# Kernel tuning notes

Measured on AMD Instinct MI355X. Metric: run time of the kernel, lower is better.

Reference implementation:

```python
"""One inference step of a 2-layer hybrid diffusion / flow-matching backbone.

Layer pattern (interleaved, M = 2 token mixers, each widened with a SiLU gate
path Mamba-block style, so each layer is a single adaLN-modulated sub-layer):
  layer 0: Fourier token mixer (FNet-style real 2-D DFT over (positions, group channels),
           4 channel groups), gated, output projection
  layer 1: windowed grouped-query attention (+-128 tokens) with learned per-head sink
           logit, QK-norm, 2-D axial rotary on latent tokens, gated, output projection

Context (un-noised prefix, modulated by c_ctx) reads only context; latent tokens read
their latent neighbourhood plus all context keys in one softmax (attention layer);
the Fourier mixer treats context and latent as two separate sequences.

Inputs:
  x_prompt   (BATCH, SEQ, D_MODEL)              context tokens of new requests
  x_sample   (DEC_BATCH, DEC_SEQ, D_MODEL)      noisy latent tokens (grid, GRID_W wide)
  cache_k_l1 (DEC_BATCH, PAST_LEN, N_KV_HEADS, HEAD_DIM)  cached context keys, layer 1
  cache_v_l1 (DEC_BATCH, PAST_LEN, N_KV_HEADS, HEAD_DIM)  cached context values, layer 1
  c          (DEC_BATCH, D_MODEL)               conditioning vector of latent requests
  c_ctx      (D_MODEL,)                         learned conditioning vector for context
  + per-layer weights.
Output tuple:
  (y_prompt (BATCH, SEQ, D_MODEL),
   y_sample (DEC_BATCH, DEC_SEQ, D_MODEL),
   new_k_l1 (BATCH, SEQ, N_KV_HEADS, HEAD_DIM),
   new_v_l1 (BATCH, SEQ, N_KV_HEADS, HEAD_DIM))
"""
import jax, jax.numpy as jnp
from jax import lax

D_MODEL = 1024
BATCH = 16
SEQ = 256
DEPTH = 2
DEC_BATCH = 2
DEC_SEQ = 1024
PAST_LEN = 256

GRID_W = 64
N_MIXERS = 2
BRANCH_WIDTH = D_MODEL
N_FOURIER_GROUPS = 4
HEAD_DIM = 64
N_HEADS = BRANCH_WIDTH // HEAD_DIM
N_KV_HEADS = 4
GQA_GROUP = N_HEADS // N_KV_HEADS
KV_WIDTH = N_KV_HEADS * HEAD_DIM
WINDOW = 128
BLOCK = 128
ROPE_THETA = 10000.0
EPS = 1e-6
NEG_INF = -1e30


def rms_norm(x, w):
    xf = x.astype(jnp.float32)
    y = xf * lax.rsqrt(jnp.mean(xf * xf, axis=-1, keepdims=True) + EPS)
    return (y * w.astype(jnp.float32)).astype(x.dtype)


def modulation(cond, w_mod, b_mod):
    m = jax.nn.silu(cond) @ w_mod + b_mod
    shift, scale, gate = jnp.split(m[:, None, :], 3, axis=-1)
    return shift, scale, gate


def modulated_norm(x, cond, norm_w, w_mod, b_mod):
    shift, scale, gate = modulation(cond, w_mod, b_mod)
    return rms_norm(x, norm_w) * (1 + scale) + shift, gate


def fourier_mix(u):
    b, s, e = u.shape
    ug = u.astype(jnp.float32).reshape(b, s, N_FOURIER_GROUPS, e // N_FOURIER_GROUPS)
    f = jnp.fft.fft2(ug, axes=(1, 3), norm="ortho")
    return jnp.real(f).reshape(b, s, e).astype(u.dtype)


def fourier_layer(x, cond, norm_w, w_mod, b_mod, w_in, w_out):
    h, gate = modulated_norm(x, cond, norm_w, w_mod, b_mod)
    u, z = jnp.split(h @ w_in, 2, axis=-1)
    y = fourier_mix(u) * jax.nn.silu(z)
    return x + gate * (y @ w_out)


def attn_project(h, w_in, q_norm_w, k_norm_w):
    b, s, _ = h.shape
    q, k, v, z = jnp.split(h @ w_in, [BRANCH_WIDTH, BRANCH_WIDTH + KV_WIDTH,
                                      BRANCH_WIDTH + 2 * KV_WIDTH], axis=-1)
    q = rms_norm(q.reshape(b, s, N_KV_HEADS, GQA_GROUP, HEAD_DIM), q_norm_w)
    k = rms_norm(k.reshape(b, s, N_KV_HEADS, HEAD_DIM), k_norm_w)
    v = v.reshape(b, s, N_KV_HEADS, HEAD_DIM)
    return q, k, v, z


def axial_rope_tables(s):
    rows = s // GRID_W
    row = jnp.repeat(jnp.arange(rows, dtype=jnp.float32), GRID_W)
    col = jnp.tile(jnp.arange(GRID_W, dtype=jnp.float32), rows)
    n_freq = HEAD_DIM // 4
    inv = ROPE_THETA ** (-jnp.arange(n_freq, dtype=jnp.float32) / n_freq)
    ang = jnp.concatenate([row[:, None] * inv, col[:, None] * inv], axis=-1)
    return jnp.cos(ang), jnp.sin(ang)


def apply_rope(x, cos, sin):
    shp = (cos.shape[0],) + (1,) * (x.ndim - 3) + (cos.shape[1],)
    c, s_ = cos.reshape(shp), sin.reshape(shp)
    xf = x.astype(jnp.float32)
    x1, x2 = jnp.split(xf, 2, axis=-1)
    return jnp.concatenate([x1 * c - x2 * s_, x1 * s_ + x2 * c], axis=-1).astype(x.dtype)


def sink_softmax(scores, sink):
    s_col = jnp.broadcast_to(sink.astype(jnp.float32).reshape(N_KV_HEADS, GQA_GROUP, 1, 1),
                             scores.shape[:-1] + (1,))
    p = jax.nn.softmax(jnp.concatenate([scores, s_col], axis=-1), axis=-1)
    return p[..., :-1]


def context_attention(q, k, v, sink):
    b, s = q.shape[:2]
    nq = s // BLOCK
    scale = HEAD_DIM ** -0.5
    qb = jnp.moveaxis(q.reshape(b, nq, BLOCK, N_KV_HEADS, GQA_GROUP, HEAD_DIM), 1, 0)
    kf, vf = k.astype(jnp.float32), v.astype(jnp.float32)

    def one_block(qi):
        sc = jnp.einsum("bqkgd,bjkd->bkgqj", qi.astype(jnp.float32), kf) * scale
        p = sink_softmax(sc, sink)
        return jnp.einsum("bkgqj,bjkd->bqkgd", p, vf)

    o = lax.map(one_block, qb)
    return jnp.moveaxis(o, 0, 1).reshape(b, s, BRANCH_WIDTH).astype(q.dtype)


def latent_attention(q, k, v, k_ctx, v_ctx, sink):
    b, s = q.shape[:2]
    nb = s // BLOCK
    scale = HEAD_DIM ** -0.5
    pad = ((0, 0), (BLOCK, BLOCK), (0, 0), (0, 0))
    kp = jnp.pad(k.astype(jnp.float32), pad).reshape(b, nb + 2, BLOCK, N_KV_HEADS, HEAD_DIM)
    vp = jnp.pad(v.astype(jnp.float32), pad).reshape(b, nb + 2, BLOCK, N_KV_HEADS, HEAD_DIM)
    kb = jnp.concatenate([kp[:, :-2], kp[:, 1:-1], kp[:, 2:]], axis=2)
    vb = jnp.concatenate([vp[:, :-2], vp[:, 1:-1], vp[:, 2:]], axis=2)
    qb = q.astype(jnp.float32).reshape(b, nb, BLOCK, N_KV_HEADS, GQA_GROUP, HEAD_DIM)
    kc, vc = k_ctx.astype(jnp.float32), v_ctx.astype(jnp.float32)

    s_loc = jnp.einsum("bnqkgd,bnjkd->bnkgqj", qb, kb) * scale
    n_i = jnp.arange(nb)[:, None, None]
    q_i = jnp.arange(BLOCK)[None, :, None]
    k_j = jnp.arange(3 * BLOCK)[None, None, :]
    kpos = n_i * BLOCK + k_j - BLOCK
    qpos = n_i * BLOCK + q_i
    valid = (jnp.abs(kpos - qpos) <= WINDOW) & (kpos >= 0) & (kpos < s)
    s_loc = jnp.where(valid[None, :, None, None], s_loc, NEG_INF)
    s_ctx = jnp.einsum("bnqkgd,bjkd->bnkgqj", qb, kc) * scale

    p = sink_softmax(jnp.concatenate([s_loc, s_ctx], axis=-1), sink)
    p_loc, p_ctx = p[..., :3 * BLOCK], p[..., 3 * BLOCK:]
    o = (jnp.einsum("bnkgqj,bnjkd->bnqkgd", p_loc, vb)
         + jnp.einsum("bnkgqj,bjkd->bnqkgd", p_ctx, vc))
    return o.reshape(b, s, BRANCH_WIDTH).astype(q.dtype)


def attn_layer_context(x, cond, norm_w, w_mod, b_mod, w_in, q_norm_w, k_norm_w, sink, w_out):
    h, gate = modulated_norm(x, cond, norm_w, w_mod, b_mod)
    q, k, v, z = attn_project(h, w_in, q_norm_w, k_norm_w)
    o = context_attention(q, k, v, sink)
    return x + gate * ((o * jax.nn.silu(z)) @ w_out), k, v


def attn_layer_latent(x, cond, k_ctx, v_ctx, norm_w, w_mod, b_mod, w_in, q_norm_w, k_norm_w,
                      sink, w_out):
    h, gate = modulated_norm(x, cond, norm_w, w_mod, b_mod)
    q, k, v, z = attn_project(h, w_in, q_norm_w, k_norm_w)
    cos, sin = axial_rope_tables(x.shape[1])
    q, k = apply_rope(q, cos, sin), apply_rope(k, cos, sin)
    o = latent_attention(q, k, v, k_ctx, v_ctx, sink)
    return x + gate * ((o * jax.nn.silu(z)) @ w_out)


def setup_inputs(seed: int = 0) -> dict:
    key = jax.random.key(seed)
    ks = jax.random.split(key, 24)
    f32 = jnp.float32
    D, E = D_MODEL, BRANCH_WIDTH
    nrm = lambda k, shape, s: jax.random.normal(k, shape, f32) * s
    return {
        "x_prompt": nrm(ks[0], (BATCH, SEQ, D), 1.0),
        "x_sample": nrm(ks[1], (DEC_BATCH, DEC_SEQ, D), 1.0),
        "cache_k_l1": nrm(ks[2], (DEC_BATCH, PAST_LEN, N_KV_HEADS, HEAD_DIM), 1.0),
        "cache_v_l1": nrm(ks[3], (DEC_BATCH, PAST_LEN, N_KV_HEADS, HEAD_DIM), 1.0),
        "c": nrm(ks[4], (DEC_BATCH, D), 1.0),
        "c_ctx": nrm(ks[5], (D,), 1.0),
        "norm_w_l0": 1.0 + nrm(ks[6], (D,), 0.02),
        "w_mod_l0": nrm(ks[7], (D, 3 * D), 0.5 * D ** -0.5),
        "b_mod_l0": nrm(ks[8], (3 * D,), 0.02),
        "w_in_l0": nrm(ks[9], (D, 2 * E), D ** -0.5),
        "w_out_l0": nrm(ks[10], (E, D), E ** -0.5),
        "norm_w_l1": 1.0 + nrm(ks[11], (D,), 0.02),
        "w_mod_l1": nrm(ks[12], (D, 3 * D), 0.5 * D ** -0.5),
        "b_mod_l1": nrm(ks[13], (3 * D,), 0.02),
        "w_in_l1": nrm(ks[14], (D, 2 * E + 2 * KV_WIDTH), D ** -0.5),
        "q_norm_w_l1": 1.0 + nrm(ks[15], (HEAD_DIM,), 0.02),
        "k_norm_w_l1": 1.0 + nrm(ks[16], (HEAD_DIM,), 0.02),
        "sink_l1": nrm(ks[17], (N_HEADS,), 0.5),
        "w_out_l1": nrm(ks[18], (E, D), E ** -0.5),
    }


def reference(x_prompt, x_sample, cache_k_l1, cache_v_l1, c, c_ctx,
              norm_w_l0, w_mod_l0, b_mod_l0, w_in_l0, w_out_l0,
              norm_w_l1, w_mod_l1, b_mod_l1, w_in_l1, q_norm_w_l1, k_norm_w_l1, sink_l1,
              w_out_l1):
    fourier_params = (norm_w_l0, w_mod_l0, b_mod_l0, w_in_l0, w_out_l0)
    attn_params = (norm_w_l1, w_mod_l1, b_mod_l1, w_in_l1, q_norm_w_l1, k_norm_w_l1, sink_l1,
                   w_out_l1)
    layer_params = (fourier_params, attn_params)
    cond_ctx = c_ctx[None, :]
    xp, xs = x_prompt, x_sample
    new_k_l1, new_v_l1 = None, None
    for i in range(DEPTH):
        p = layer_params[i]
        if i % N_MIXERS == 0:
            xp = fourier_layer(xp, cond_ctx, *p)
            xs = fourier_layer(xs, c, *p)
        else:
            xp, new_k_l1, new_v_l1 = attn_layer_context(xp, cond_ctx, *p)
            xs = attn_layer_latent(xs, c, cache_k_l1, cache_v_l1, *p)
    return (xp, xs, new_k_l1, new_v_l1)
```

## Files before the change

kernel.hip:

```cpp
#include <hip/hip_runtime.h>
#include <hip/hip_cooperative_groups.h>
#include <stdint.h>
#include <cstdio>
namespace cg = cooperative_groups;

#ifndef SINGLE_LAUNCH
#define SINGLE_LAUNCH 1
#endif

typedef unsigned short bf16_t;
typedef short bf16x8 __attribute__((ext_vector_type(8)));
typedef float f32x16 __attribute__((ext_vector_type(16)));
typedef float f32x4 __attribute__((ext_vector_type(4)));
typedef unsigned u32x4 __attribute__((ext_vector_type(4)));
typedef unsigned u32x2 __attribute__((ext_vector_type(2)));
#define DEVI __device__ __forceinline__

constexpr int NTOK = 6144, NCTX = 4096, D = 1024;
constexpr float EPSV = 1e-6f;
constexpr float LOG2E = 1.4426950408889634f;

constexpr size_t WS_MOD = 0;
constexpr size_t WS_WT0IN = 1 << 20;
constexpr size_t WS_WT0OUT = WS_WT0IN + (size_t)2048 * 1024 * 2;
// ... 533 lines not shown
                        u32x2 o1, o2;
                        o1.x = cvt_pk_bf16(x1[0] * qs, x1[1] * qs); o1.y = cvt_pk_bf16(x1[2] * qs, x1[3] * qs);
                        o2.x = cvt_pk_bf16(x2[0] * qs, x2[1] * qs); o2.y = cvt_pk_bf16(x2[2] * qs, x2[3] * qs);
                        if ((g & 1) == 0) { keep1 = o1; keep2 = o2; }
                        else { put8(wl, mb * 32 + fr, (g - 1) + fh, keep1, o1); put8(wl, mb * 32 + fr, 4 + (g - 1) + fh, keep2, o2); }
                    } else {
                        const int kc = nbase - 1024;
                        u32x2 o1, o2;
                        o1.x = cvt_pk_bf16(x1[0], x1[1]); o1.y = cvt_pk_bf16(x1[2], x1[3]);
                        o2.x = cvt_pk_bf16(x2[0], x2[1]); o2.y = cvt_pk_bf16(x2[2], x2[3]);
                        if ((g & 1) == 0) { keep1 = o1; keep2 = o2; }
                        else { put8(wl, mb * 32 + fr, (g - 1) + fh, keep1, o1); put8(wl, mb * 32 + fr, 4 + (g - 1) + fh, keep2, o2); }
                        if (!lat) {
                            f32x4 f1 = {x1[0], x1[1], x1[2], x1[3]}, f2 = {x2[0], x2[1], x2[2], x2[3]};
                            *(f32x4*)(outk + (size_t)m * 256 + kc + d0) = f1;
                            *(f32x4*)(outk + (size_t)m * 256 + kc + 32 + d0) = f2;
                        }
                    }
                }
            }
            if (isq) flush8<64>(wl, fh * 32 + fr, [&](int r) { return Q + (size_t)(mbase + r) * D + nbase; });
            else flush8<64>(wl, fh * 32 + fr, [&](int r) { return KB + (size_t)(mbase + r) * 256 + (nbase - 1024); });
        } else if (nbase < 1536) {
            const int vc = nbase - 1280, kvh = vc >> 6;
            bf16_t* vtb; int S, sbase;
            if (!lat) { S = 256; sbase = mbase & 255; vtb = VTB + ((size_t)((mbase >> 8) * 4 + kvh) * 64) * 256; }
            else { const int t = mbase - NCTX; S = 1024; sbase = t & 1023; vtb = VTB + (size_t)16 * 4 * 64 * 256 + ((size_t)((t >> 10) * 4 + kvh) * 64) * 1024; }
#pragma unroll
            for (int mb = 0; mb < 2; ++mb) {
                const int m = mbase + mb * 32 + fr;
                const int cpos = swap23(mb * 32 + fr);
                unsigned char* wcol = wl + ((cpos & 7) << 1);
                const int cch = cpos >> 3;
#pragma unroll
                for (int nb = 0; nb < 2; ++nb)
#pragma unroll
                    for (int g = 0; g < 4; ++g) {
                        const int d0 = nb * 32 + 8 * g + 4 * fh;
#pragma unroll
                        for (int e = 0; e < 4; ++e) { const int d = d0 + e; *(bf16_t*)(wcol + d * 128 + ((cch ^ (d & 7)) << 4)) = f2bf(acc[mb][nb][4 * g + e]); }
                        if (!lat) {
                            f32x4 f = {acc[mb][nb][4 * g], acc[mb][nb][4 * g + 1], acc[mb][nb][4 * g + 2], acc[mb][nb][4 * g + 3]};
                            *(f32x4*)(outv + (size_t)m * 256 + vc + d0) = f;
                        }
                    }
            }
            flush8<64>(wl, fh * 32 + fr, [&](int r) { return vtb + (size_t)r * S + sbase; });
        } else {
            const int zc = nbase - 1536;
#pragma unroll
            for (int mb = 0; mb < 2; ++mb)
#pragma unroll
                for (int nb = 0; nb < 2; ++nb)
#pragma unroll
                    for (int g = 0; g < 4; ++g) {
                        const int m = mbase + mb * 32 + fr, n = zc + nb * 32 + 8 * g + 4 * fh;
                        u32x2 o; o.x = cvt_pk_bf16(silu_f(acc[mb][nb][4 * g]), silu_f(acc[mb][nb][4 * g + 1]));
                        o.y = cvt_pk_bf16(silu_f(acc[mb][nb][4 * g + 2]), silu_f(acc[mb][nb][4 * g + 3]));
                        if ((g & 1) == 0) keep1 = o; else put8(wl, mb * 32 + fr, nb * 4 + (g - 1) + fh, keep1, o);
                    }
            flush8<64>(wl, fh * 32 + fr, [&](int r) { return SZ + (size_t)(mbase + r) * D + zc; });
        }
    }
};

DEVI void attn_item(const Params& p, int item, unsigned char* lds) {
    const int lane = threadIdx.x & 63, w = threadIdx.x >> 6, fr = lane & 31, fh = lane >> 5;
    const bf16_t* Q = (const bf16_t*)(p.ws + WS_Q);
    const bf16_t* KB = (const bf16_t*)(p.ws + WS_KB);
    const bf16_t* VTB = (const bf16_t*)(p.ws + WS_VTB);
    const bf16_t* KC = (const bf16_t*)(p.ws + WS_KC);
    const bf16_t* VCT = (const bf16_t*)(p.ws + WS_VCT);
    const bf16_t* SZ = (const bf16_t*)(p.ws + WS_SZ);
    bf16_t* Y = (bf16_t*)(p.ws + WS_Y);
    bool lat; int b, kvh, qb, tb;
    if (item < 256) { lat = true; b = item >> 7; kvh = (item >> 5) & 3; qb = item & 31; tb = NCTX + b * 1024; }
    else { const int it = item - 256; lat = false; b = it >> 5; kvh = (it >> 3) & 3; qb = it & 7; tb = b * 256; }
    const int head = kvh * 4 + w;
    const int qtok = tb + qb * 32 + fr;
    bf16x8 qf[4];
#pragma unroll
    for (int ks = 0; ks < 4; ++ks) qf[ks] = *(const bf16x8*)(Q + (size_t)qtok * D + head * 64 + ks * 16 + fh * 8);
    float m_run = p.sink[head] * LOG2E, l_run = 1.f;
    f32x16 O[2];
#pragma unroll
    for (int i = 0; i < 2; ++i)
#pragma unroll
        for (int r = 0; r < 16; ++r) O[i][r] = 0.f;

    int nloc, k_lo = 0; const bf16_t *kloc, *vloc; int ldloc;
    if (lat) {
        k_lo = qb - 4 < 0 ? 0 : qb - 4; const int k_hi = qb + 4 > 31 ? 31 : qb + 4; nloc = k_hi - k_lo + 1;
        kloc = KB + (size_t)(tb + k_lo * 32) * 256 + kvh * 64;
        vloc = VTB + (size_t)16 * 4 * 64 * 256 + ((size_t)(b * 4 + kvh) * 64) * 1024 + k_lo * 32; ldloc = 1024;
    } else {
        nloc = 8; kloc = KB + (size_t)tb * 256 + kvh * 64; vloc = VTB + ((size_t)(b * 4 + kvh) * 64) * 256; ldloc = 256;
    }
    const int nblk = lat ? nloc + 8 : 8;
    const bf16_t* kcb = KC + (size_t)(b * 256) * 256 + kvh * 64;
    const bf16_t* vcb = VCT + ((size_t)(b * 4 + kvh) * 64) * 256;
    const int tid = threadIdx.x;
    const int kkey = tid >> 3, kch = tid & 7, vd = tid >> 2, vch = tid & 3;
    const unsigned kst = kkey * 128 + ((kch ^ ((kkey >> 1) & 7)) << 4), vst = 4096 + vd * 64 + ((vch ^ ((vd >> 2) & 3)) << 4);
    const unsigned ksw = (fr >> 1) & 7, vsw = (fr >> 2) & 3;
    u32x4 kA, vA, kB, vB;
#define LOADKV(j, KR, VR) { const bf16_t *kp_, *vp_; int ldv_; \
        if ((j) < nloc) { kp_ = kloc + (size_t)(j) * 32 * 256; vp_ = vloc + (j) * 32; ldv_ = ldloc; } \
        else { const int c_ = (j) - nloc; kp_ = kcb + (size_t)c_ * 32 * 256; vp_ = vcb + c_ * 32; ldv_ = 256; } \
        KR = *(const u32x4*)(kp_ + (size_t)kkey * 256 + kch * 8); VR = *(const u32x4*)(vp_ + (size_t)vd * ldv_ + vch * 8); }
    auto compute = [&](int j) {
        const unsigned char* lb = lds + (j & 1) * 8192;
        bf16x8 kf[4], vf[4];
#pragma unroll
        for (int ks = 0; ks < 4; ++ks) kf[ks] = *(const bf16x8*)(lb + fr * 128 + (((2 * ks + fh) ^ ksw) << 4));
#pragma unroll
        for (int s2 = 0; s2 < 2; ++s2)
#pragma unroll
            for (int db = 0; db < 2; ++db) vf[s2 * 2 + db] = *(const bf16x8*)(lb + 4096 + (db * 32 + fr) * 64 + (((2 * s2 + fh) ^ vsw) << 4));
        f32x16 s;
#pragma unroll
        for (int r = 0; r < 16; ++r) s[r] = 0.f;
#pragma unroll
        for (int ks = 0; ks < 4; ++ks) s = __builtin_amdgcn_mfma_f32_32x32x16_bf16(kf[ks], qf[ks], s, 0, 0, 0);
        if (lat && j < nloc) {
            const int kb = k_lo + j;
            const int mode = (kb == qb - 4) ? 1 : (kb == qb + 4) ? 2 : 0;
            if (mode) {
                const int dpos = (kb - qb) * 32;
#pragma unroll
                for (int r = 0; r < 16; ++r) {
                    const int rel = dpos + (r & 3) + 8 * (r >> 2) + 4 * fh - fr;
                    const bool ok = mode == 1 ? (rel >= -128) : (rel <= 128);
                    if (!ok) s[r] = -1e30f;
                }
            }
        }
        float mx = s[0];
#pragma unroll
        for (int r = 1; r < 16; ++r) mx = fmaxf(mx, s[r]);
        mx = xhalf_max(mx);
        const float m_new = fmaxf(m_run, mx);
        const float alpha = __builtin_amdgcn_exp2f(m_run - m_new);
        float rs = 0.f;
#pragma unroll
        for (int r = 0; r < 16; ++r) { s[r] = __builtin_amdgcn_exp2f(s[r] - m_new); rs += s[r]; }
        rs = xhalf_sum(rs);
        l_run = l_run * alpha + rs; m_run = m_new;
#pragma unroll
        for (int i = 0; i < 2; ++i)
#pragma unroll
            for (int r = 0; r < 16; ++r) O[i][r] *= alpha;
#pragma unroll
        for (int s2 = 0; s2 < 2; ++s2) {
            union { u32x4 u; bf16x8 v; } pf;
            pf.u.x = cvt_pk_bf16(s[8 * s2 + 0], s[8 * s2 + 1]); pf.u.y = cvt_pk_bf16(s[8 * s2 + 2], s[8 * s2 + 3]);
            pf.u.z = cvt_pk_bf16(s[8 * s2 + 4], s[8 * s2 + 5]); pf.u.w = cvt_pk_bf16(s[8 * s2 + 6], s[8 * s2 + 7]);
#pragma unroll
            for (int db = 0; db < 2; ++db) O[db] = __builtin_amdgcn_mfma_f32_32x32x16_bf16(vf[s2 * 2 + db], pf.v, O[db], 0, 0, 0);
        }
    };
    LOADKV(0, kA, vA)
    *(u32x4*)(lds + kst) = kA; *(u32x4*)(lds + vst) = vA;
    if (nblk > 1) LOADKV(1, kA, vA)
    if (nblk > 2) LOADKV(2, kB, vB)
    __syncthreads();
    for (int j = 0; j < nblk; j += 2) {
        compute(j);
        if (j + 1 < nblk) { *(u32x4*)(lds + 8192 + kst) = kA; *(u32x4*)(lds + 8192 + vst) = vA; }
        if (j + 3 < nblk) LOADKV(j + 3, kA, vA)
        __syncthreads();
        if (j + 1 < nblk) {
            compute(j + 1);
            if (j + 2 < nblk) { *(u32x4*)(lds + kst) = kB; *(u32x4*)(lds + vst) = vB; }
            if (j + 4 < nblk) LOADKV(j + 4, kB, vB)
            __syncthreads();
        }
    }
#undef LOADKV
    const float il = 1.f / l_run;
    u32x2 keepy = {0u, 0u};
#pragma unroll
    for (int db = 0; db < 2; ++db)
#pragma unroll
        for (int g = 0; g < 4; ++g) {
            const int col = head * 64 + db * 32 + 8 * g + 4 * fh;
            const u32x2 z = *(const u32x2*)(SZ + (size_t)qtok * D + col);
            const float z0 = __uint_as_float(z.x << 16), z1 = __uint_as_float(z.x & 0xffff0000u);
            const float z2 = __uint_as_float(z.y << 16), z3 = __uint_as_float(z.y & 0xffff0000u);
            u32x2 o; o.x = cvt_pk_bf16(O[db][4 * g] * il * z0, O[db][4 * g + 1] * il * z1);
            o.y = cvt_pk_bf16(O[db][4 * g + 2] * il * z2, O[db][4 * g + 3] * il * z3);
            if ((g & 1) == 0) keepy = o; else put8(lds + w * 8192, fr, db * 4 + (g - 1) + fh, keepy, o);
        }
    flush8<32>(lds + w * 8192, lane, [&](int r) { return Y + (size_t)(tb + qb * 32 + r) * D + head * 64; });
    __syncthreads();
}


#define XB_TMO      128
#define XB_XCNT(j)  (256  + 64 * (j))
#define XB_XSUB(j)  (1280 + 64 * (j))
#define XB_XGEN(j)  (2304 + 64 * (j))
#define XB_TOP      3328
#define XB_TOPGEN   3392
#define XCD_BAR_WORDS 3456
#define XB_SPIN_CAP (1u << 18)
#define LAS __attribute__((address_space(3)))
DEVI unsigned xb_ld(unsigned* p)              { return __hip_atomic_load(p, __ATOMIC_RELAXED, __HIP_MEMORY_SCOPE_AGENT); }
DEVI unsigned xb_add(unsigned* p, unsigned v) { return __hip_atomic_fetch_add(p, v, __ATOMIC_RELAXED, __HIP_MEMORY_SCOPE_AGENT); }
DEVI unsigned xb_xcc_id() { return (unsigned)__builtin_amdgcn_s_getreg((3 << 11) | 20) & 0xFu; }
#define XB_SPIN(cond, bar) do { unsigned _sp = 0; while (cond) { __builtin_amdgcn_s_sleep(1); \
    if ((++_sp & 255u) == 0u) { if (xb_ld(&(bar)[XB_TMO])) break; if (_sp > XB_SPIN_CAP) { atomicAdd(&(bar)[XB_TMO], 1u); break; } } } } while (0)
struct XcdBarrier { unsigned* bar; unsigned x; volatile LAS unsigned* st; };
DEVI XcdBarrier xcd_barrier_post(unsigned* bar, volatile LAS unsigned* st) {
    XcdBarrier b; b.bar = bar; b.x = xb_xcc_id(); b.st = st;
    if (threadIdx.x == 0) (void)xb_add(&bar[XB_XCNT(b.x)], 1u);
    return b;
}
DEVI void xcd_barrier_complete(unsigned* bar, unsigned x, unsigned& nloc, unsigned& nx) {
    const unsigned G = gridDim.x * gridDim.y * gridDim.z;
    unsigned sum, cnt, mine, sp = 0u;
    for (;;) {
        sum = 0u; cnt = 0u; mine = 0u;
#pragma unroll
        for (unsigned j = 0; j < 16; ++j) { const unsigned c = xb_ld(&bar[XB_XCNT(j)]); sum += c; cnt += (c > 0u) ? 1u : 0u; mine = (j == x) ? c : mine; }
        if (sum == G) break;
        __builtin_amdgcn_s_sleep(1);
        if ((++sp & 255u) == 0u) { if (xb_ld(&bar[XB_TMO])) break; if (sp > XB_SPIN_CAP) { atomicAdd(&bar[XB_TMO], 1u); break; } }
    }
    nloc = mine > 0u ? mine : 1u; nx = cnt > 0u ? cnt : 1u;
}
DEVI void xcd_barrier(const XcdBarrier& b) {
    asm volatile("s_waitcnt vmcnt(0)" ::: "memory");
    __syncthreads();
    if (threadIdx.x == 0) {
        unsigned* bar = b.bar;
        __builtin_amdgcn_s_waitcnt(0);
        unsigned nloc = b.st[0], nx = b.st[1];
        if (nloc == 0u) { xcd_barrier_complete(bar, b.x, nloc, nx); b.st[0] = nloc; b.st[1] = nx; }
        const unsigned old = xb_add(&bar[XB_XSUB(b.x)], 1u);
        const unsigned gen = old / nloc;
        if (old + 1u == (gen + 1u) * nloc) {
            __builtin_amdgcn_fence(__ATOMIC_RELEASE, "agent");
            asm volatile("s_waitcnt vmcnt(0)" ::: "memory");
            const unsigned og = xb_add(&bar[XB_TOP], 1u);
            const unsigned tg = og / nx;
            if (og + 1u == (tg + 1u) * nx) xb_add(&bar[XB_TOPGEN], 1u);
            else XB_SPIN(xb_ld(&bar[XB_TOPGEN]) == tg, bar);
            __builtin_amdgcn_fence(__ATOMIC_ACQUIRE, "agent");
            xb_add(&bar[XB_XGEN(b.x)], 1u);
            asm volatile("s_waitcnt vmcnt(0)" ::: "memory");
        } else {
            XB_SPIN(xb_ld(&bar[XB_XGEN(b.x)]) == gen, bar);
            __builtin_amdgcn_fence(__ATOMIC_ACQUIRE, "agent");
            asm volatile("s_waitcnt vmcnt(0)" ::: "memory");
        }
    }
    __syncthreads();
}

DEVI void run_phase(const Params& p, int ph, unsigned char* lds) {
    const int G = gridDim.x;
    bf16_t* H = (bf16_t*)(p.ws + WS_H);
    bf16_t* U = (bf16_t*)(p.ws + WS_U);
    bf16_t* SZ = (bf16_t*)(p.ws + WS_SZ);
    bf16_t* VT = (bf16_t*)(p.ws + WS_VT);
    bf16_t* Y = (bf16_t*)(p.ws + WS_Y);
    float* X1 = (float*)(p.ws + WS_X1);
    const float* mod = (const float*)(p.ws + WS_MOD);
    switch (ph) {
    case 0: {
        phase0(p, lds);
        if (threadIdx.x == 0) {
            unsigned* cnt = (unsigned*)(p.ws + WS_CNT); unsigned sp = 0;
            while (__hip_atomic_load(cnt, __ATOMIC_RELAXED, __HIP_MEMORY_SCOPE_AGENT) < 384u) { __builtin_amdgcn_s_sleep(4); if (++sp > (1u << 22)) break; }
        }
        __syncthreads();
        const float* modp = (const float*)(p.ws + WS_MODP);
        if (blockIdx.x < 72) {
            const int i = blockIdx.x * 256 + threadIdx.x, l = i / 9216, j = i % 3072;
            float s = (l ? p.b_mod1 : p.b_mod0)[j];
#pragma unroll
            for (int ks = 0; ks < 4; ++ks) s += __hip_atomic_load(modp + ks * 18432 + i, __ATOMIC_RELAXED, __HIP_MEMORY_SCOPE_AGENT);
            ((float*)(p.ws + WS_MOD))[i] = s;
        }
        float* lmod = (float*)lds;
        {
            float tmp[24];
#pragma unroll
            for (int q = 0; q < 24; ++q) {
                const int i = threadIdx.x + 256 * q, src_i = (i >> 11) * 3072 + (i & 2047);
                float s = p.b_mod0[i & 2047];
#pragma unroll
                for (int ks = 0; ks < 4; ++ks) s += __hip_atomic_load(modp + ks * 18432 + src_i, __ATOMIC_RELAXED, __HIP_MEMORY_SCOPE_AGENT);
                tmp[q] = s;
            }
#pragma unroll
            for (int q = 0; q < 24; ++q) lmod[threadIdx.x + 256 * q] = tmp[q];
        }
        __syncthreads();
        phase_norm(p, 0, lmod);
    } break;
    case 2: {
        EpiInL0 e{U, SZ};
        for (int t = blockIdx.x; t < 768; t += G) {
            const int tt = xcd_remap(t, 768);
            gemm_tile(H, D, (const bf16_t*)(p.ws + WS_WT0IN), D, 16, lds, e, (tt >> 4) * 128, (tt & 15) * 128);
        }
        if (G == 512) { if (blockIdx.x >= 256) bias1_items(p, blockIdx.x - 256, 256); }
        else bias1_items(p, blockIdx.x, G);
    } break;
    case 3: {
        for (int t = blockIdx.x; t < 768; t += G) {
            const int tt = xcd_remap(t, 768);
            const int mt = tt & 3, g = (tt >> 2) & 3, nt = tt >> 4;
            EpiChanDft e{VT, g};
            gemm_tile((const bf16_t*)(p.ws + WS_TW256), 256, U + g * 256, D, 4, lds, e, mt * 128, nt * 128);
        }
    } break;
    case 4: {
        for (int t = blockIdx.x; t < 512; t += G) {
            if (t < 256) {
                const int nt = t & 1, mt = (t >> 1) & 15, bg = t >> 5;
                EpiSeqDft<1> e{SZ, Y, NCTX + (bg >> 2) * 1024, bg & 3};
                gemm_tile<1>((const bf16_t*)(p.ws + WS_TS1024), 2048, VT + (size_t)64 * 256 * 512 + (size_t)bg * 256 * 2048, 2048, 32, lds, e, mt * 64, nt * 128);
            } else {
                const int u = t - 256, nt = u & 1, mt = (u >> 1) & 1, bg = u >> 2;
                EpiSeqDft<2> e{SZ, Y, (bg >> 2) * 256, bg & 3};
                gemm_tile<2>((const bf16_t*)(p.ws + WS_TS256), 512, VT + (size_t)bg * 256 * 512, 512, 8, lds, e, mt * 128, nt * 128);
            }
        }
    } break;
    case 5: {
        EpiOut<true, 2> e{p.x_prompt, p.x_sample, mod, X1, p.norm_w1, mod + 3 * 3072, H, (float*)(p.ws + WS_ROWSS)};
        EpiOut<true, 1> e1{p.x_prompt, p.x_sample, mod, X1, p.norm_w1, mod + 3 * 3072, H, (float*)(p.ws + WS_ROWSS)};
        if (G == 512) {
            if (blockIdx.x < 256) { const int tt = xcd_remap(blockIdx.x, 256); gemm_tile<2>(Y, D, (const bf16_t*)(p.ws + WS_WT0OUT), D, 16, lds, e, (tt >> 3) * 128, (tt & 7) * 128); }
            else { const int tt = xcd_remap(blockIdx.x - 256, 256); gemm_tile<1>(Y, D, (const bf16_t*)(p.ws + WS_WT0OUT), D, 16, lds, e1, 4096 + (tt >> 3) * 64, (tt & 7) * 128); }
        } else
        for (int t = blockIdx.x; t < 384; t += G) {
            const int tt = xcd_remap(t, 384);
            gemm_tile(Y, D, (const bf16_t*)(p.ws + WS_WT0OUT), D, 16, lds, e, (tt >> 3) * 128, (tt & 7) * 128);
        }
    } break;
    case 7: {
        EpiInL1 e{p.qnw, p.knw, (const float*)(p.ws + WS_ROPEC), (const float*)(p.ws + WS_ROPES),
                  (bf16_t*)(p.ws + WS_Q), (bf16_t*)(p.ws + WS_KB), (bf16_t*)(p.ws + WS_VTB), SZ,
                  p.out + (size_t)NTOK * D, p.out + (size_t)NTOK * D + (size_t)NCTX * 256,
                  (const float*)(p.ws + WS_ROWSS), (const float*)(p.ws + WS_BIAS1)};
        for (int t = blockIdx.x; t < 960; t += G) {
            const int tt = xcd_remap(t, 960);
            gemm_tile(H, D, (const bf16_t*)(p.ws + WS_WT1IN), D, 16, lds, e, (tt / 20) * 128, (tt % 20) * 128);
        }
    } break;
    case 8: {
        if (G == 512) {
            if (blockIdx.x < 256) attn_item(p, blockIdx.x, lds);
            else { attn_item(p, 256 + 2 * (blockIdx.x - 256), lds); attn_item(p, 257 + 2 * (blockIdx.x - 256), lds); }
        } else
            for (int t = blockIdx.x; t < 768; t += G) attn_item(p, t, lds);
    } break;
    case 9: {
        EpiOut<false, 2> e{X1, X1 + (size_t)NCTX * D, mod + 3 * 3072, p.out, nullptr, nullptr, nullptr, nullptr};
        EpiOut<false, 1> e1{X1, X1 + (size_t)NCTX * D, mod + 3 * 3072, p.out, nullptr, nullptr, nullptr, nullptr};
        if (G == 512) {
            if (blockIdx.x < 256) { const int tt = xcd_remap(blockIdx.x, 256); gemm_tile<2>(Y, D, (const bf16_t*)(p.ws + WS_WT1OUT), D, 16, lds, e, (tt >> 3) * 128, (tt & 7) * 128); }
            else { const int tt = xcd_remap(blockIdx.x - 256, 256); gemm_tile<1>(Y, D, (const bf16_t*)(p.ws + WS_WT1OUT), D, 16, lds, e1, 4096 + (tt >> 3) * 64, (tt & 7) * 128); }
        } else
        for (int t = blockIdx.x; t < 384; t += G) {
            const int tt = xcd_remap(t, 384);
            gemm_tile(Y, D, (const bf16_t*)(p.ws + WS_WT1OUT), D, 16, lds, e, (tt >> 3) * 128, (tt & 7) * 128);
        }
    } break;
    }
}

__global__ void __launch_bounds__(256, 2) mega(Params p) {
    __shared__ __attribute__((aligned(16))) unsigned char lds[65536 + 16];
    cg::grid_group grid = cg::this_grid();
#if SINGLE_LAUNCH
    volatile LAS unsigned* st = (volatile LAS unsigned*)(lds + 65536);
    if (threadIdx.x < 4) st[threadIdx.x] = 0u;
    __syncthreads();
    XcdBarrier bar = xcd_barrier_post((unsigned*)(p.ws + WS_BAR), st);
    if (p.ph_hi == 777) grid.sync();
#ifndef REP_PH
#define REP_PH -1
#endif
#ifndef REP_SY
#define REP_SY 0
#endif
#define PH(n) run_phase(p, n, lds); if (REP_PH == n) run_phase(p, n, lds);
#define SY() xcd_barrier(bar); if (REP_SY) xcd_barrier(bar);
#else
    const int lo = (int)p.ph_lo, hi = (int)p.ph_hi;
#define PH(n) if (lo <= n && n < hi) run_phase(p, n, lds);
#define SY()
#endif
    PH(0) SY() PH(2) SY() PH(3) SY() PH(4) SY() PH(5) SY() PH(7) SY() PH(8) SY() PH(9)
}

extern "C" void kernel_launch(void* const* d_in, const int* in_sizes, int n_in, void* d_out, int out_size, void* d_ws, size_t ws_size, hipStream_t stream) {
    static int grid_blocks = 0;
    if (!grid_blocks) {
        int dev = 0, cus = 0, per_cu = 0;
        hipGetDevice(&dev);
        hipDeviceGetAttribute(&cus, hipDeviceAttributeMultiprocessorCount, dev);
        hipOccupancyMaxActiveBlocksPerMultiprocessor(&per_cu, mega, 256, 0);
        if (per_cu > 2) per_cu = 2;
        if (per_cu < 1) per_cu = 1;
        grid_blocks = cus * per_cu;
    }
    Params p{};
    const float* const* in = (const float* const*)d_in;
    p.x_prompt = in[0]; p.x_sample = in[1]; p.cache_k = in[2]; p.cache_v = in[3]; p.c = in[4]; p.c_ctx = in[5];
    p.norm_w0 = in[6]; p.w_mod0 = in[7]; p.b_mod0 = in[8]; p.w_in0 = in[9]; p.w_out0 = in[10];
    p.norm_w1 = in[11]; p.w_mod1 = in[12]; p.b_mod1 = in[13]; p.w_in1 = in[14]; p.qnw = in[15]; p.knw = in[16]; p.sink = in[17]; p.w_out1 = in[18];
    p.out = (float*)d_out; p.ws = (unsigned char*)d_ws;
#if SINGLE_LAUNCH
    p.ph_lo = 0; p.ph_hi = 10;
    hipMemsetAsync((unsigned char*)d_ws + WS_BAR, 0, 16384, stream);
    void* args[] = {&p};
    hipError_t e = hipLaunchCooperativeKernel((void*)mega, dim3(grid_blocks), dim3(256), args, 0, stream);
    if (e != hipSuccess) fprintf(stderr, "cooperative launch failed: %s (grid %d)\n", hipGetErrorString(e), grid_blocks);
#else
    for (int ph = 0; ph < 10; ++ph) {
        p.ph_lo = ph; p.ph_hi = ph + 1;
        hipLaunchKernelGGL(mega, dim3(grid_blocks), dim3(256), 0, stream, p);
    }
#endif
}
```

Measured before the change: 291.4 us.

## Fuse channel-DFT GEMM into input-projection phase and drop a grid barrier

Phase 3 (the channel DFT GEMM over 256-wide groups) is merged into phase 2. Each block that computes two 128-wide U tiles covering one 128-row strip of one channel group then runs the channel DFT on that strip from its own output, after a local fence and workgroup barrier. The other blocks handle the gate half of the input projection and the bias work. This removes one grid-wide barrier and reuses freshly written tiles that are likely still in cache, at the cost of an uneven per-block load: 192 blocks do two input tiles plus four DFT tiles while others do one to three tiles.

```diff
diff --git a/kernel.hip b/kernel.hip
--- a/kernel.hip
+++ b/kernel.hip
@@ -859,19 +859,39 @@
     } break;
     case 2: {
         EpiInL0 e{U, SZ};
-        for (int t = blockIdx.x; t < 768; t += G) {
-            const int tt = xcd_remap(t, 768);
-            gemm_tile(H, D, (const bf16_t*)(p.ws + WS_WT0IN), D, 16, lds, e, (tt >> 4) * 128, (tt & 15) * 128);
-        }
-        if (G == 512) { if (blockIdx.x >= 256) bias1_items(p, blockIdx.x - 256, 256); }
-        else bias1_items(p, blockIdx.x, G);
-    } break;
-    case 3: {
-        for (int t = blockIdx.x; t < 768; t += G) {
-            const int tt = xcd_remap(t, 768);
-            const int mt = tt & 3, g = (tt >> 2) & 3, nt = tt >> 4;
-            EpiChanDft e{VT, g};
-            gemm_tile((const bf16_t*)(p.ws + WS_TW256), 256, U + g * 256, D, 4, lds, e, mt * 128, nt * 128);
+        const bf16_t* W0 = (const bf16_t*)(p.ws + WS_WT0IN);
+        auto run_list = [&](int kind, int a, int bq, int cnt) {
+#pragma unroll 1
+            for (int i = 0; i < cnt; ++i) {
+                int m0v, n0v;
+                if (kind == 0) { m0v = a * 128; n0v = bq * 256 + i * 128; }
+                else { const int zt = a + i; m0v = (zt >> 3) * 128; n0v = 1024 + (zt & 7) * 128; }
+                asm volatile("" : "+s"(m0v), "+s"(n0v));
+                gemm_tile(H, D, W0, D, 16, lds, e, m0v, n0v);
+            }
+            if (kind == 0) {
+                __builtin_amdgcn_fence(__ATOMIC_RELEASE, "workgroup");
+                asm volatile("s_waitcnt vmcnt(0)" ::: "memory");
+                __syncthreads();
+                __builtin_amdgcn_fence(__ATOMIC_ACQUIRE, "workgroup");
+                EpiChanDft ec{VT, bq};
+#pragma unroll 1
+                for (int m4 = 0; m4 < 4; ++m4) {
+                    int m0v = m4 * 128, n0v = a * 128;
+                    asm volatile("" : "+s"(m0v), "+s"(n0v));
+                    gemm_tile((const bf16_t*)(p.ws + WS_TW256), 256, U + bq * 256, D, 4, lds, ec, m0v, n0v);
+                }
+            }
+        };
+        if (G == 512) {
+            const int b = blockIdx.x;
+            if (b < 192) { const int tt = (b & 7) * 24 + (b >> 3); run_list(0, tt >> 2, tt & 3, 2); }
+            else if (b < 256) run_list(1, 3 * (b - 192), 0, 3);
+            else if (b < 448) { const int l = b - 256; run_list(1, 192 + (l & 7) * 24 + (l >> 3), 0, 1); }
+            else bias1_items(p, b - 448, 64);
+        } else {
+            for (int it = blockIdx.x; it < 576; it += G) { if (it < 192) run_list(0, it >> 2, it & 3, 2); else run_list(1, it - 192, 0, 1); }
+            bias1_items(p, blockIdx.x, G);
         }
     } break;
     case 4: {
@@ -953,7 +973,7 @@
 #define PH(n) if (lo <= n && n < hi) run_phase(p, n, lds);
 #define SY()
 #endif
-    PH(0) SY() PH(2) SY() PH(3) SY() PH(4) SY() PH(5) SY() PH(7) SY() PH(8) SY() PH(9)
+    PH(0) SY() PH(2) SY() PH(4) SY() PH(5) SY() PH(7) SY() PH(8) SY() PH(9)
 }
 
 extern "C" void kernel_launch(void* const* d_in, const int* in_sizes, int n_in, void* d_out, int out_size, void* d_ws, size_t ws_size, hipStream_t stream) {
```

Measured after the change: 287.8 us. No clear change (-1.2%).
